# Performance work log

Hardware: AMD Instinct MI355X
Metric: run time of the kernel (lower is better)

## Reference

```python
import math
import jax, jax.numpy as jnp
from jax import lax
import numpy as np

D_MODEL = 1024
BATCH = 16
SEQ = 256
DEPTH = 4
DEC_BATCH = 8
DEC_SEQ = 4096
PAST_LEN = 256

GRID_W = 64
HEAD_DIM = 64
N_EVEN = (DEPTH + 1) // 2
N_ODD = DEPTH // 2
H_A = D_MODEL // (2 * HEAD_DIM)
WIN_R = 8
WIN_C = 16
H_B = D_MODEL // (2 * HEAD_DIM)
DK_B = HEAD_DIM
DV_B = HEAD_DIM
GLA_RANK = 16
GLA_TAU = 16.0
H_C = D_MODEL // (2 * HEAD_DIM)
KV_C = H_C // 4
WIN_1D = 128
ROPE_BASE = 10000.0
H_D = D_MODEL // (2 * HEAD_DIM)
DK_D = HEAD_DIM
DV_D = HEAD_DIM
SHORT_CONV = 3
CHUNK = 64
Q_BLOCK = 128
D_FF = ((8 * D_MODEL // 3 + 127) // 128) * 128
FFN_CONV = 3
EPS = 1e-6
EV_SIZES = (H_A * HEAD_DIM, H_A * HEAD_DIM, H_A * HEAD_DIM, H_B * DK_B, H_B * DK_B, H_B * DV_B, 2 * GLA_RANK, H_B * DV_B)
OD_SIZES = (H_C * HEAD_DIM, KV_C * HEAD_DIM, KV_C * HEAD_DIM, H_D * DK_D, H_D * DK_D, H_D * DV_D, 2 * H_D, 2 * H_D, H_D * DV_D)
EV_IN = sum(EV_SIZES)
OD_IN = sum(OD_SIZES)
EV_OUT = H_A * HEAD_DIM + H_B * DV_B
OD_OUT = H_C * HEAD_DIM + H_D * DV_D
F32 = jnp.float32


def rmsnorm(x, g):
    xf = x.astype(F32)
    y = xf * lax.rsqrt(jnp.mean(xf * xf, axis=-1, keepdims=True) + EPS)
    return (y * g.astype(F32)).astype(x.dtype)


def l2norm(x):
    return x * lax.rsqrt(jnp.sum(x * x, axis=-1, keepdims=True) + EPS)


def split_cols(p, sizes):
    cuts = [int(s) for s in np.cumsum(sizes)[:-1]]
    return jnp.split(p, cuts, axis=-1)


def adaln(cond, w, b):
    return jnp.split(jax.nn.silu(cond) @ w + b, 6, axis=-1)


def modulate(h, shift, scale):
    return h * (1.0 + scale) + shift


def dwconv(x, w):
    K = w.shape[0]
    T = x.shape[1]
    pad = K // 2
    xp = jnp.pad(x, ((0, 0), (pad, pad), (0, 0)))
    out = xp[:, 0:T] * w[0]
    for i in range(1, K):
        out = out + xp[:, i:i + T] * w[i]
    return out


def softmax_sink(s, sink):
    if sink is None:
        return jax.nn.softmax(s, axis=-1)
    m = jnp.maximum(jnp.max(s, axis=-1, keepdims=True), sink)
    e = jnp.exp(s - m)
    return e / (jnp.sum(e, axis=-1, keepdims=True) + jnp.exp(sink - m))


def axial_rope(x):
    T = x.shape[1]
    t = jnp.arange(T)
    half = HEAD_DIM // 2
    quarter = half // 2
    inv = 1.0 / (ROPE_BASE ** (jnp.arange(quarter, dtype=F32) / quarter))

    def rot(xa, pos):
        ang = pos.astype(F32)[:, None] * inv[None, :]
        cos = jnp.cos(ang)[None, :, None, :]
        sin = jnp.sin(ang)[None, :, None, :]
        x1, x2 = xa[..., :quarter], xa[..., quarter:]
        return jnp.concatenate([x1 * cos - x2 * sin, x1 * sin + x2 * cos], axis=-1)

    xf = x.astype(F32)
    out = jnp.concatenate([rot(xf[..., :half], t // GRID_W), rot(xf[..., half:], t % GRID_W)], axis=-1)
    return out.astype(x.dtype)


def dense_attn(q, k, v, sink):
    B, Tq, Hq, Dh = q.shape
    Hk = k.shape[1]
    G = Hq // Hk
    nb = Tq // Q_BLOCK
    qb = q.reshape(B, nb, Q_BLOCK, Hk, G, Dh).swapaxes(0, 1)
    sk = None if sink is None else sink.astype(F32).reshape(Hk, G, 1, 1)
    scale = Dh ** -0.5

    def one(qblk):
        s = jnp.einsum('bqkgd,bksd->bkgqs', qblk, k).astype(F32) * scale
        p = softmax_sink(s, sk).astype(v.dtype)
        return jnp.einsum('bkgqs,bksd->bqkgd', p, v)

    o = lax.map(one, qb)
    return o.swapaxes(0, 1).reshape(B, Tq, Hq, Dh)


def neighborhood_attn(q, k, v, rpb, ck, cv):
    B, T, H, Dh = q.shape
    R = T // GRID_W
    kr = min(WIN_R, R)
    kc = WIN_C
    qg = q.reshape(B, R, GRID_W, H, Dh)
    kg = k.reshape(B, R, GRID_W, H, Dh)
    vg = v.reshape(B, R, GRID_W, H, Dh)
    col = jnp.arange(GRID_W)
    col_idx = jnp.clip(col - kc // 2, 0, GRID_W - kc)[:, None] + jnp.arange(kc)[None, :]
    dc = col_idx - col[:, None] + (WIN_C - 1)
    scale = Dh ** -0.5
    rpb32 = rpb.astype(F32)

    def one(i):
        r0 = jnp.clip(i - kr // 2, 0, R - kr)
        kb = lax.dynamic_slice_in_dim(kg, r0, kr, axis=1)[:, :, col_idx]
        vb = lax.dynamic_slice_in_dim(vg, r0, kr, axis=1)[:, :, col_idx]
        qi = lax.dynamic_index_in_dim(qg, i, axis=1, keepdims=False)
        dr = r0 + jnp.arange(kr) - i + (WIN_R - 1)
        bias = rpb32[:, dr[None, :, None], dc[:, None, :]]
        s_loc = jnp.einsum('bwhd,brwchd->bhwrc', qi, kb).astype(F32) * scale + bias
        s_loc = s_loc.reshape(B, H, GRID_W, kr * kc)
        s_ctx = jnp.einsum('bwhd,bhld->bhwl', qi, ck).astype(F32) * scale
        p = jax.nn.softmax(jnp.concatenate([s_loc, s_ctx], axis=-1), axis=-1).astype(v.dtype)
        p_loc = p[..., :kr * kc].reshape(B, H, GRID_W, kr, kc)
        return (jnp.einsum('bhwrc,brwchd->bwhd', p_loc, vb)
                + jnp.einsum('bhwl,bhld->bwhd', p[..., kr * kc:], cv))

    o = lax.map(one, jnp.arange(R))
    return o.swapaxes(0, 1).reshape(B, T, H, Dh)


def window_attn(q, k, v, sink, ck, cv):
    B, T, Hq, Dh = q.shape
    Hk = k.shape[2]
    G = Hq // Hk
    blk = Q_BLOCK
    nb = T // blk
    pad = ((0, 0), (blk, blk), (0, 0), (0, 0))
    kp = jnp.pad(k, pad)
    vp = jnp.pad(v, pad)
    sk = sink.astype(F32).reshape(1, Hk, G, 1, 1)
    scale = Dh ** -0.5

    def one(n):
        q0 = n * blk
        qn = lax.dynamic_slice_in_dim(q, q0, blk, axis=1).reshape(B, blk, Hk, G, Dh)
        kn = lax.dynamic_slice_in_dim(kp, q0, 3 * blk, axis=1)
        vn = lax.dynamic_slice_in_dim(vp, q0, 3 * blk, axis=1)
        qpos = q0 + jnp.arange(blk)
        kpos = q0 - blk + jnp.arange(3 * blk)
        valid = ((jnp.abs(kpos[None, :] - qpos[:, None]) <= WIN_1D)
                 & (kpos >= 0)[None, :] & (kpos < T)[None, :])
        s_loc = jnp.einsum('bqkgd,bskd->bkgqs', qn, kn).astype(F32) * scale
        s_loc = jnp.where(valid, s_loc, -jnp.inf)
        s_ctx = jnp.einsum('bqkgd,bksd->bkgqs', qn, ck).astype(F32) * scale
        p = softmax_sink(jnp.concatenate([s_loc, s_ctx], axis=-1), sk).astype(v.dtype)
        o = (jnp.einsum('bkgqs,bskd->bqkgd', p[..., :3 * blk], vn)
             + jnp.einsum('bkgqs,bksd->bqkgd', p[..., 3 * blk:], cv))
        return o.reshape(B, blk, Hq, Dh)

    o = lax.map(one, jnp.arange(nb))
    return o.swapaxes(0, 1).reshape(B, T, Hq, Dh)


def gla_scan(q, k, v, g, s0):
    B, T, H, dk = q.shape
    dv = v.shape[-1]
    n = T // CHUNK
    q, k, v, g = [a.reshape(B, n, CHUNK, H, a.shape[-1]) for a in (q, k, v, g)]
    G = jnp.cumsum(g, axis=2)
    G_last = G[:, :, -1:]
    q_t = q * jnp.exp(G)
    k_t = k * jnp.exp(-G)
    k_end = k * jnp.exp(G_last - G)
    causal = jnp.tril(jnp.ones((CHUNK, CHUNK), bool))
    att = jnp.where(causal, jnp.einsum('bnchd,bnshd->bnhcs', q_t, k_t), 0.0)
    o_intra = jnp.einsum('bnhcs,bnshv->bnchv', att, v)
    u = jnp.einsum('bnshd,bnshv->bnhdv', k_end, v)
    decay = jnp.exp(G_last[:, :, 0])

    def step(S, inp):
        d, du = inp
        return d[..., None] * S + du, S

    S_fin, S_start = lax.scan(step, s0, (decay.swapaxes(0, 1), u.swapaxes(0, 1)))
    o_inter = jnp.einsum('bnchd,bnhdv->bnchv', q_t, S_start.swapaxes(0, 1))
    return (o_intra + o_inter).reshape(B, T, H, dv), S_fin


def delta_scan(q, k, v, beta, g, s0):
    B, T, H, dk = q.shape
    dv = v.shape[-1]
    n = T // CHUNK
    blk = lambda a: a.reshape((B, n, CHUNK) + a.shape[2:]).swapaxes(2, 3)
    q, k, v, beta, g = [blk(a) for a in (q, k, v, beta, g)]
    G = jnp.cumsum(g, axis=-1)
    lower = jnp.tril(jnp.ones((CHUNK, CHUNK), bool))
    strict = jnp.tril(jnp.ones((CHUNK, CHUNK), bool), -1)
    diff = G[..., :, None] - G[..., None, :]
    gam = jnp.where(lower, jnp.exp(jnp.where(lower, diff, 0.0)), 0.0)
    k_beta = k * beta[..., None]
    a_mat = jnp.where(strict, jnp.einsum('bnhcd,bnhsd->bnhcs', k_beta, k) * gam, 0.0)
    m_mat = a_mat + jnp.eye(CHUNK, dtype=F32)
    rhs = jnp.concatenate([v * beta[..., None], k_beta * jnp.exp(G)[..., None]], axis=-1)
    sol = lax.linalg.triangular_solve(m_mat, rhs, left_side=True, lower=True, unit_diagonal=True)
    w_val, k_cum = sol[..., :dv], sol[..., dv:]
    a_qk = jnp.einsum('bnhcd,bnhsd->bnhcs', q, k) * gam
    q_g = q * jnp.exp(G)[..., None]
    k_end = k * jnp.exp(G[..., -1:] - G)[..., None]
    d_last = jnp.exp(G[..., -1])

    def step(S, inp):
        aqk, wv, kc, qg, ke, d = inp
        v_new = wv - jnp.einsum('bhcd,bhdv->bhcv', kc, S)
        o = jnp.einsum('bhcd,bhdv->bhcv', qg, S) + jnp.einsum('bhcs,bhsv->bhcv', aqk, v_new)
        S = S * d[..., None, None] + jnp.einsum('bhcd,bhcv->bhdv', ke, v_new)
        return S, o
# ... rest of the reference not shown
```

## Files before the change

kernel.hip:

```cpp
#include <hip/hip_runtime.h>
#include <hip/hip_cooperative_groups.h>
#include <cstdio>
namespace cg = cooperative_groups;

#ifndef MK_MULTI
#define MK_MULTI 0
#endif

#define DI __device__ __forceinline__
#define DN __device__ __noinline__
typedef unsigned short u16;
typedef __attribute__((ext_vector_type(8))) short bf16x8;
typedef __attribute__((ext_vector_type(4))) short s16x4;
typedef __attribute__((ext_vector_type(16))) float f32x16;
#define MFMA(a, b, c) __builtin_amdgcn_mfma_f32_32x32x16_bf16((a), (b), (c), 0, 0, 0)

static constexpr int NP_ = 4096, NT_ = 36864;
static constexpr int EVN = 3616, ODN = 2848;
static constexpr size_t OFF_AK = 37748736, OFF_AV = 41943040, OFF_SB = 46137344, OFF_CK = 48234496, OFF_CV = 49283072, OFF_SD = 50331648;
static constexpr size_t LW = 13500416, WO_UP = 0, WO_DN = 5767168, WO_IN = 8650752, WO_OUT = 12451840;
static constexpr int NPH = 34;
static constexpr int SMEM_BYTES = 80 * 1024;

struct P {
  const float *x_prompt, *x_sample, *cache_a_k, *cache_a_v, *state_b, *cache_c_k, *cache_c_v, *state_d, *c, *c_ctx, *ada_w, *ada_b,
      *norm1_g, *norm2_g, *ffn_up, *ffn_conv, *ffn_down, *ev_w_in, *ev_w_out, *a_rpb, *b_w_g2, *b_b_g, *b_norm_g, *od_w_in, *od_w_out,
      *c_sink, *d_conv, *d_a_log, *d_dt_bias, *d_norm_g, *final_g;
  float* out;
  u16 *hn, *proj, *ot1, *wt;
  float *mods, *rope;
  int* cnt;
  int* flags;
  char* ring;
  unsigned* bar;
};

typedef __attribute__((ext_vector_type(2))) __bf16 bf2_t;
typedef __attribute__((ext_vector_type(2))) float f2_t;
typedef __attribute__((ext_vector_type(4))) unsigned u32x4_t;
DI unsigned pk2(float a, float b) { const f2_t v = {a, b}; return __builtin_bit_cast(unsigned, __builtin_convertvector(v, bf2_t)); }
DI u16 f2bf(float x) { return __builtin_bit_cast(u16, (__bf16)x); }
DI float bf2f(u16 b) { return __uint_as_float(((unsigned)b) << 16); }
DI int crow(int i, int h) { return (i & 3) + 8 * (i >> 2) + 4 * h; }
template <int S> DI bf16x8 packs(const f32x16& x) {
  u32x4_t v;
  v[0] = pk2(x[8 * S], x[8 * S + 1]); v[1] = pk2(x[8 * S + 2], x[8 * S + 3]); v[2] = pk2(x[8 * S + 4], x[8 * S + 5]); v[3] = pk2(x[8 * S + 6], x[8 * S + 7]);
  return __builtin_bit_cast(bf16x8, v);
}
DI bf16x8 ld2x4(const u16* p) {
  s16x4 lo = *(const s16x4*)p, hi = *(const s16x4*)(p + 8);
  return __builtin_shufflevector(lo, hi, 0, 1, 2, 3, 4, 5, 6, 7);
}
DI float siluf(float x) { return x / (1.f + __expf(-x)); }
DI int opq(int x) { asm volatile("" : "+v"(x)); return x; }
DI float shx(float v, int lane, int o) { return __int_as_float(__builtin_amdgcn_ds_bpermute((lane ^ o) << 2, __float_as_int(v))); }
template <class T> DI T* uni(T* q) { return q; }
DI void zero16(f32x16& a) {
#pragma unroll
  for (int i = 0; i < 16; ++i) a[i] = 0.f;
}

DI void prep_phase(const P* __restrict__ gp, char* smem) {
  const P& p = *gp;
  int tid_ = threadIdx.x; asm volatile("" : "+v"(tid_)); const int tid = tid_;
  const int NWT = 4 * (1408 + 704 + 256) + 2 * (928 + 736);
  const int NADA = 384;
  const int total = NWT + NADA + 1;
  for (int item = blockIdx.x; item < total; item += gridDim.x) {
    if (item < NWT) {
      int rem = item; const float* src = nullptr; u16* dst = nullptr; int K = 0, N = 0, NPd = 0;
      for (int l = 0; l < 4; ++l) {
        const int jj = l >> 1; const bool ev = !(l & 1);
        const int nin = ev ? 928 : 736;
        if (rem < 1408) { src = p.ffn_up + (size_t)l * 1024 * 5632; dst = p.wt + l * LW + WO_UP; K = 1024; N = 5632; NPd = 5632; break; }
        rem -= 1408;
        if (rem < 704) { src = p.ffn_down + (size_t)l * 2816 * 1024; dst = p.wt + l * LW + WO_DN; K = 2816; N = 1024; NPd = 1024; break; }
        rem -= 704;
        if (rem < nin) { src = ev ? p.ev_w_in + (size_t)jj * 1024 * EVN : p.od_w_in + (size_t)jj * 1024 * ODN; dst = p.wt + l * LW + WO_IN; K = 1024; N = ev ? EVN : ODN; NPd = ev ? 3712 : 2944; break; }
        rem -= nin;
        if (rem < 256) { src = (ev ? p.ev_w_out : p.od_w_out) + (size_t)jj * 1024 * 1024; dst = p.wt + l * LW + WO_OUT; K = 1024; N = 1024; NPd = 1024; break; }
        rem -= 256;
      }
      const int ntn = NPd >> 6;
      const int tk = rem / ntn, tn = rem - tk * ntn;
      const int scol0 = (N == 5632) ? ((tn & 1) * 2816 + (tn >> 1) * 64) : tn * 64;
      float* T = (float*)smem;
      __syncthreads();
#pragma unroll
      for (int i = 0; i < 16; ++i) {
        const int k = i * 4 + (tid >> 6), n = tid & 63;
        const int gn = scol0 + n;
        T[k * 65 + n] = (gn < N) ? src[(size_t)(tk * 64 + k) * N + gn] : 0.f;
      }
      __syncthreads();
#pragma unroll
      for (int i = 0; i < 2; ++i) {
        const int q = tid + 256 * i; const int n = q & 63, kc = q >> 6;
        const int pn = tn * 64 + n; const int nt32 = pn >> 5, rr = pn & 31;
        const int kstep = tk * 4 + (kc >> 1), hh = kc & 1;
        bf16x8 w;
#pragma unroll
        for (int j = 0; j < 8; ++j) w[j] = (short)f2bf(T[(kc * 8 + j) * 65 + n]);
        *(bf16x8*)(dst + ((size_t)(nt32 * (K >> 4) + kstep) * 64 + hh * 32 + rr) * 8) = w;
      }
    } else if (item < NWT + NADA) {
      const int it = item - NWT; const int l = it / 96, cgp = it - l * 96; const int n0 = cgp * 64;
      float* sc = (float*)smem;
      float* red = sc + 9 * 1024;
      __syncthreads();
      for (int idx = tid; idx < 9 * 1024; idx += 256) {
        const int ci = idx >> 10, k = idx & 1023;
        const float x = ci < 8 ? p.c[ci * 1024 + k] : p.c_ctx[k];
        sc[idx] = x / (1.f + expf(-x));
      }
      __syncthreads();
      const int wave = tid >> 6, lane = tid & 63;
      float acc[9];
#pragma unroll
      for (int ci = 0; ci < 9; ++ci) acc[ci] = 0.f;
      const float* wp = p.ada_w + ((size_t)l * 1024 + wave * 256) * 6144 + n0 + lane;
#pragma unroll 8
      for (int k = 0; k < 256; ++k) {
        const float wv = wp[(size_t)k * 6144];
#pragma unroll
        for (int ci = 0; ci < 9; ++ci) acc[ci] += sc[ci * 1024 + wave * 256 + k] * wv;
      }
#pragma unroll
      for (int ci = 0; ci < 9; ++ci) red[(wave * 9 + ci) * 64 + lane] = acc[ci];
      __syncthreads();
      for (int idx = tid; idx < 576; idx += 256) {
        const int ci = idx >> 6, col = idx & 63;
        const float s = red[(0 * 9 + ci) * 64 + col] + red[(1 * 9 + ci) * 64 + col] + red[(2 * 9 + ci) * 64 + col] + red[(3 * 9 + ci) * 64 + col];
        p.mods[(size_t)(l * 9 + ci) * 6144 + n0 + col] = s + p.ada_b[l * 6144 + n0 + col];
      }
    } else {
      if (tid < 8) p.cnt[tid] = 0;
      for (int i = tid; i < 8 * 8320; i += 256) p.flags[i] = 0;
      for (int idx = tid; idx < 1024; idx += 256) {
        const int pos = idx >> 4, fi = idx & 15;
        const float inv = powf(10000.f, -(float)fi / 16.f);
        const float ang = (float)pos * inv;
        p.rope[idx * 2] = cosf(ang); p.rope[idx * 2 + 1] = sinf(ang);
      }
    }
  }
}

DI void norm_phase(const P* __restrict__ gp, int l, int which, bool first, bool fin) {
  const P& p = *gp;
  int tid_ = threadIdx.x; asm volatile("" : "+v"(tid_)); const int tid = tid_, lane = tid & 63, wave = tid >> 6;
  for (int item = blockIdx.x; item < NT_ / 8; item += gridDim.x) {
    float4 v[2][4];
    float ss[2];
#pragma unroll
    for (int u = 0; u < 2; ++u) {
      const int tok = item * 8 + u * 4 + wave;
      const float* src = first ? (tok < NP_ ? p.x_prompt + (size_t)tok * 1024 : p.x_sample + (size_t)(tok - NP_) * 1024) : p.out + (size_t)tok * 1024;
#pragma unroll
      for (int i = 0; i < 4; ++i) v[u][i] = ((const float4*)src)[lane + 64 * i];
    }
#pragma unroll
    for (int u = 0; u < 2; ++u) {
      float a = 0.f;
#pragma unroll
      for (int i = 0; i < 4; ++i) a += v[u][i].x * v[u][i].x + v[u][i].y * v[u][i].y + v[u][i].z * v[u][i].z + v[u][i].w * v[u][i].w;
#pragma unroll
      for (int o = 32; o >= 1; o >>= 1) a += shx(a, lane, o);
      ss[u] = a;
    }
#pragma unroll
    for (int u = 0; u < 2; ++u) {
      const int tok = item * 8 + u * 4 + wave;
      const float rstd = rsqrtf(ss[u] * (1.f / 1024.f) + 1e-6f);
      if (fin) {
#pragma unroll
        for (int i = 0; i < 4; ++i) {
          const float4 g = ((const float4*)p.final_g)[lane + 64 * i];
          float4 y; y.x = v[u][i].x * rstd * g.x; y.y = v[u][i].y * rstd * g.y; y.z = v[u][i].z * rstd * g.z; y.w = v[u][i].w * rstd * g.w;
          ((float4*)(p.out + (size_t)tok * 1024))[lane + 64 * i] = y;
        }
      } else {
        const int ci = tok < NP_ ? 8 : (tok - NP_) >> 12;
        const float* md = p.mods + (size_t)(l * 9 + ci) * 6144 + which * 3072;
        const float* gpp = (which ? p.norm2_g : p.norm1_g) + l * 1024;
#pragma unroll
        for (int i = 0; i < 4; ++i) {
          const float4 g = ((const float4*)gpp)[lane + 64 * i];
          const float4 sh = ((const float4*)md)[lane + 64 * i];
          const float4 sc = ((const float4*)(md + 1024))[lane + 64 * i];
          ushort4 o;
          o.x = f2bf(v[u][i].x * rstd * g.x * (1.f + sc.x) + sh.x);
          o.y = f2bf(v[u][i].y * rstd * g.y * (1.f + sc.y) + sh.y);
          o.z = f2bf(v[u][i].z * rstd * g.z * (1.f + sc.z) + sh.z);
          o.w = f2bf(v[u][i].w * rstd * g.w * (1.f + sc.w) + sh.w);
          ((ushort4*)(p.hn + (size_t)tok * 1024))[lane + 64 * i] = o;
          if (first) ((float4*)(p.out + (size_t)tok * 1024))[lane + 64 * i] = v[u][i];
        }
      }
    }
  }
}

DI uint4 ldsel(const u16* pv, const u16* safe, unsigned ok) {
  uint4 t = *(const uint4*)(ok ? pv : safe);
  if (!ok) { t.x = 0; t.y = 0; t.z = 0; t.w = 0; }
  return t;
}
enum { EPI_PROJ = 0, EPI_RES = 1, EPI_FFN = 2 };

template <int EPI>
DI void gemm_phase(const P* __restrict__ gp, int l, char* smem, const u16* __restrict__ A, int lda, const u16* __restrict__ B, int ldb, int K, int MT,
                   int NTn, int gsel) {
  const P& p = *gp;
  u16* As = (u16*)smem;
  int tid_ = threadIdx.x; asm volatile("" : "+v"(tid_)); const int tid = tid_, lane = tid & 63, wave = tid >> 6, r = lane & 31, h = lane >> 5;
  const int KT = K >> 6;
  const bool even = !(l & 1); const int jj = l >> 1;
  const int ntiles = MT * NTn;
  const int nlb = gridDim.x >> 3, xcd = blockIdx.x & 7, lb = blockIdx.x >> 3;
  for (int it = 0;; ++it) {
    const int g = (it * 8 + xcd) * nlb + lb;
    if (g >= ntiles) break;
    const int SM = nlb >> 3;
    const int band = g / (SM * NTn); const int rem = g - band * SM * NTn;
    const int nt = rem / SM, mt = band * SM + (rem - nt * SM);
    int seqbase = 0, L = 0, tin0 = 0;
    if (EPI == EPI_FFN) {
      if (mt < 48) { const int sq = mt / 3; L = 256; seqbase = sq * 256; tin0 = (mt - sq * 3) * 126; }
      else { const int m2 = mt - 48; const int sq = m2 / 33; L = 4096; seqbase = NP_ + sq * 4096; tin0 = (m2 - sq * 33) * 126; }
    }
    const int row0 = tid >> 3, kc0 = (tid & 7) * 8;
    const long arow0 = (EPI == EPI_FFN) ? (long)seqbase + tin0 - 1 + row0 : (long)mt * 128 + row0;
    const u16* abase = A + arow0 * lda + kc0;
    unsigned avalid = 0;
#pragma unroll
    for (int i = 0; i < 4; ++i) {
      if (EPI == EPI_FFN) { const int ts = tin0 - 1 + row0 + 32 * i; if (ts >= 0 && ts < L) avalid |= 1u << i; }
      else avalid |= 1u << i;
    }
    const u16* bb0 = B + ((size_t)((nt * 4 + wave) * (K >> 4)) * 64 + lane) * 8;
    f32x16 acc[2][2];
#pragma unroll
    for (int a = 0; a < 2; ++a)
#pragma unroll
      for (int b = 0; b < 2; ++b) zero16(acc[a][b]);
#define GLD_A(i, ko) ldsel(abase + (size_t)(32 * (i)) * lda + (ko), A, (avalid >> (i)) & 1u)
#define GLD_BF(dst, kt_) { const u16* q_ = bb0 + (size_t)(kt_) * 2048; \
      dst[0] = *(const bf16x8*)(q_); dst[1] = *(const bf16x8*)(q_ + 512); dst[2] = *(const bf16x8*)(q_ + 1024); dst[3] = *(const bf16x8*)(q_ + 1536); }
    uint4 ra0 = GLD_A(0, 0), ra1 = GLD_A(1, 0), ra2 = GLD_A(2, 0), ra3 = GLD_A(3, 0);
    uint4 sa0 = GLD_A(0, 64), sa1 = GLD_A(1, 64), sa2 = GLD_A(2, 64), sa3 = GLD_A(3, 64);
    bf16x8 bc[4], bn[4];
    GLD_BF(bc, 0);
    GLD_BF(bn, 1);
#define LSTORE(buf, A0, A1, A2, A3) { \
      u16* ad = As + (buf) * 9216 + row0 * 72 + kc0; \
      *(uint4*)(ad) = A0; *(uint4*)(ad + 32 * 72) = A1; *(uint4*)(ad + 64 * 72) = A2; *(uint4*)(ad + 96 * 72) = A3; }
#define COMPUTE(buf, BF, KN) { \
      const u16* Ab = As + (buf) * 9216 + r * 72 + h * 8; \
      const bool more_ = (KN) < KT; const u16* q_ = bb0 + (size_t)(KN) * 2048; \
      _Pragma("unroll") for (int ks = 0; ks < 4; ++ks) { \
        const bf16x8 a0 = *(const bf16x8*)(Ab + ks * 16); \
        const bf16x8 a1 = *(const bf16x8*)(Ab + 32 * 72 + ks * 16); \
        const bf16x8 a2 = *(const bf16x8*)(Ab + 64 * 72 + ks * 16); \
        const bf16x8 a3 = *(const bf16x8*)(Ab + 96 * 72 + ks * 16); \
        acc[0][0] = MFMA(a0, BF[ks], acc[0][0]); acc[0][1] = MFMA(a1, BF[ks], acc[0][1]); \
        acc[1][0] = MFMA(a2, BF[ks], acc[1][0]); acc[1][1] = MFMA(a3, BF[ks], acc[1][1]); \
        if (more_) BF[ks] = *(const bf16x8*)(q_ + ks * 512); } }
    LSTORE(0, ra0, ra1, ra2, ra3);
    ra0 = GLD_A(0, 128); ra1 = GLD_A(1, 128); ra2 = GLD_A(2, 128); ra3 = GLD_A(3, 128);
    __syncthreads();
    for (int kt = 0; kt < KT; kt += 2) {
      COMPUTE(0, bc, kt + 2);
      LSTORE(1, sa0, sa1, sa2, sa3);
      if (kt + 3 < KT) {
        const int ko = (kt + 3) * 64;
        sa0 = GLD_A(0, ko); sa1 = GLD_A(1, ko); sa2 = GLD_A(2, ko); sa3 = GLD_A(3, ko);
      }
      __syncthreads();
      COMPUTE(1, bn, kt + 3);
      if (kt + 2 < KT) {
        LSTORE(0, ra0, ra1, ra2, ra3);
        if (kt + 4 < KT) {
          const int ko = (kt + 4) * 64;
          ra0 = GLD_A(0, ko); ra1 = GLD_A(1, ko); ra2 = GLD_A(2, ko); ra3 = GLD_A(3, ko);
        }
      }
      __syncthreads();
    }
    if (EPI == EPI_PROJ) {
      const int N = even ? EVN : ODN;
#pragma unroll
      for (int tm = 0; tm < 2; ++tm)
#pragma unroll
        for (int tn = 0; tn < 2; ++tn) {
          const int col = nt * 128 + wave * 32 + r;
          if (col < N) {
#pragma unroll
            for (int i = 0; i < 16; ++i) {
              const int row = mt * 128 + (tm * 2 + tn) * 32 + crow(i, h);
              const float v = acc[tm][tn][i];
              p.proj[(size_t)row * N + col] = f2bf(v);
              if (row < NP_) {
                const int b = row >> 8, t = row & 255, d = col & 63;
                if (even) {
                  if (col >= 512 && col < 1536) {
                    const int wh = (col - 512) >> 9, hh = ((col - 512) >> 6) & 7;
                    p.out[(wh ? OFF_AV : OFF_AK) + ((size_t)(((b * 2 + jj) * 8 + hh) * 256 + t)) * 64 + d] = v;
                  }
                } else {
                  if (col >= 512 && col < 768) {
                    const int wh = (col - 512) >> 7, kv = ((col - 512) >> 6) & 1;
                    p.out[(wh ? OFF_CV : OFF_CK) + ((size_t)(((b * 2 + jj) * 2 + kv) * 256 + t)) * 64 + d] = v;
                  }
                }
              }
            }
          }
        }
    } else if (EPI == EPI_RES) {
#pragma unroll
      for (int tm = 0; tm < 2; ++tm)
#pragma unroll
        for (int tn = 0; tn < 2; ++tn) {
          const int col = nt * 128 + wave * 32 + r;
#pragma unroll
          for (int i = 0; i < 16; ++i) {
            const int row = mt * 128 + (tm * 2 + tn) * 32 + crow(i, h);
            const int ci = row < NP_ ? 8 : (row - NP_) >> 12;
            const float g = p.mods[(size_t)(l * 9 + ci) * 6144 + gsel * 1024 + col];
            float* xp = p.out + (size_t)row * 1024 + col;
            *xp = *xp + g * acc[tm][tn][i];
          }
        }
    } else {
      __syncthreads();
      float* U = (float*)smem;
#pragma unroll
      for (int tm = 0; tm < 2; ++tm)
#pragma unroll
        for (int tn = 0; tn < 2; ++tn)
#pragma unroll
          for (int i = 0; i < 16; ++i) U[((tm * 2 + tn) * 32 + crow(i, h)) * 132 + wave * 32 + r] = acc[tm][tn][i];
      __syncthreads();
      const float* cw = p.ffn_conv + (size_t)l * 3 * 5632;
      const int f = tid & 63, rg = tid >> 6; const int fg = nt * 64 + f;
      const float wa0 = cw[fg], wa1 = cw[5632 + fg], wa2 = cw[2 * 5632 + fg];
      const float wg0 = cw[2816 + fg], wg1 = cw[5632 + 2816 + fg], wg2 = cw[2 * 5632 + 2816 + fg];
      u16* act = p.proj;
      {
        const int rbeg = 1 + 32 * rg, rend = rg == 3 ? 126 : 32 * rg + 32;
        float ap = U[(rbeg - 1) * 132 + f], ac = U[rbeg * 132 + f];
        float gp_ = U[(rbeg - 1) * 132 + 64 + f], gc = U[rbeg * 132 + 64 + f];
        for (int rr = rbeg; rr <= rend; ++rr) {
          const int ts = tin0 - 1 + rr;
          if (ts >= L) break;
          const float an = U[(rr + 1) * 132 + f], gn = U[(rr + 1) * 132 + 64 + f];
          const float a = wa0 * ap + wa1 * ac + wa2 * an;
          const float g = wg0 * gp_ + wg1 * gc + wg2 * gn;
          act[(size_t)(seqbase + ts) * 2816 + fg] = f2bf(a * siluf(g));
          ap = ac; ac = an; gp_ = gc; gc = gn;
        }
      }
      __syncthreads();
    }
  }
}

template <int MODE>
DI void attn_item(const P* __restrict__ gp, int jj, int it, char* smem) {
  const P& p = *gp;
  const u16* projp = uni(p.proj); u16* hnp = uni(p.hn); const float* ropep = uni(p.rope);
  u16* Ks = (u16*)smem; u16* Vt = Ks + 64 * 72; float* rpb_s = (float*)(Vt + 64 * 72);
  int tid_ = threadIdx.x; asm volatile("" : "+v"(tid_)); const int tid = tid_, lane = tid & 63, wave = tid >> 6, r = lane & 31, h = lane >> 5;
  constexpr bool EVENL = (MODE == 0 || MODE == 1);
  constexpr bool LAT = (MODE == 1 || MODE == 3);
  constexpr int PS = EVENL ? EVN : ODN;
  int b, hq, qb, tokbase;
  if (!LAT) { b = it >> 4; hq = (it >> 1) & 7; qb = it & 1; tokbase = b * 256; }
  else { b = it >> 8; hq = (it >> 5) & 7; qb = it & 31; tokbase = NP_ + b * 4096; }
  const int hk = EVENL ? hq : (hq >> 2);
  const int kcol = 512 + hk * 64, vcol = (EVENL ? 1024 : 640) + hk * 64, qcol = hq * 64;
  const int tq = qb * 128 + wave * 32 + r;
  const size_t qtok = (size_t)tokbase + tq;
  __syncthreads();
  if (MODE == 1) { for (int i = tid; i < 465; i += 256) rpb_s[i] = p.a_rpb[(size_t)(jj * 8 + hq) * 465 + i]; }
  bf16x8 qf[4];
#pragma unroll
  for (int s = 0; s < 4; ++s) qf[s] = *(const bf16x8*)(projp + qtok * PS + qcol + 16 * s + 8 * h);
  if (MODE == 3) {
    const int prow = tq >> 6, pcol = tq & 63;
#pragma unroll
    for (int half = 0; half < 2; ++half) {
      const int pos = half ? pcol : prow;
#pragma unroll
      for (int j = 0; j < 8; ++j) {
        const float cs = ropep[(pos * 16 + 8 * h + j) * 2], sn = ropep[(pos * 16 + 8 * h + j) * 2 + 1];
        const float x1 = bf2f((u16)qf[2 * half][j]), x2 = bf2f((u16)qf[2 * half + 1][j]);
        qf[2 * half][j] = (short)f2bf(x1 * cs - x2 * sn);
        qf[2 * half + 1][j] = (short)f2bf(x1 * sn + x2 * cs);
      }
    }
  }
  float m_run = -1e30f, l_run = 0.f;
  if (MODE == 2 || MODE == 3) { m_run = p.c_sink[jj * 8 + hq]; l_run = h == 0 ? 1.f : 0.f; }
  f32x16 ot[2]; zero16(ot[0]); zero16(ot[1]);
  int loc0 = 0, nloc = 0;
  if (MODE == 1) {
    const int qi0 = 2 * qb;
    const int rlo = min(max(qi0 - 4, 0), 56), rhi = min(max(qi0 + 1 - 4, 0), 56) + 7;
    loc0 = rlo; nloc = rhi - rlo + 1;
  } else if (MODE == 3) {
    loc0 = max(0, 2 * qb - 2); nloc = min(63, 2 * qb + 3) - loc0 + 1;
  }
  const int qi = tq >> 6, qw = tq & 63;
  const int r0w = min(max(qi - 4, 0), 56), c0w = min(max(qw - 8, 0), 48);
  const int key = tid >> 2, seg = tid & 3;
  for (int kb = 0; kb < 4 + nloc; ++kb) {
    const bool isctx = kb < 4;
    const int blk = isctx ? kb : loc0 + kb - 4;
    __syncthreads();
    {
      float kf[16], vf[16];
      if (LAT && isctx) {
        const float* kc = (MODE == 1) ? p.cache_a_k + ((size_t)((b * 2 + jj) * 8 + hk)) * 16384 : p.cache_c_k + ((size_t)((b * 2 + jj) * 2 + hk)) * 16384;
        const float* vc = (MODE == 1) ? p.cache_a_v + ((size_t)((b * 2 + jj) * 8 + hk)) * 16384 : p.cache_c_v + ((size_t)((b * 2 + jj) * 2 + hk)) * 16384;
        const float4* kp4 = (const float4*)(kc + (size_t)(blk * 64 + key) * 64 + seg * 16);
        const float4* vp4 = (const float4*)(vc + (size_t)(blk * 64 + key) * 64 + seg * 16);
#pragma unroll
        for (int e = 0; e < 4; ++e) {
          const float4 a = kp4[e], c = vp4[e];
          kf[4 * e] = a.x; kf[4 * e + 1] = a.y; kf[4 * e + 2] = a.z; kf[4 * e + 3] = a.w;
          vf[4 * e] = c.x; vf[4 * e + 1] = c.y; vf[4 * e + 2] = c.z; vf[4 * e + 3] = c.w;
        }
      } else {
        const u16* rowp = projp + ((size_t)tokbase + blk * 64 + key) * PS;
        const bf16x8 k0 = *(const bf16x8*)(rowp + kcol + seg * 16), k1 = *(const bf16x8*)(rowp + kcol + seg * 16 + 8);
        const bf16x8 v0 = *(const bf16x8*)(rowp + vcol + seg * 16), v1 = *(const bf16x8*)(rowp + vcol + seg * 16 + 8);
#pragma unroll
        for (int e = 0; e < 8; ++e) { kf[e] = bf2f((u16)k0[e]); kf[8 + e] = bf2f((u16)k1[e]); vf[e] = bf2f((u16)v0[e]); vf[8 + e] = bf2f((u16)v1[e]); }
        if (MODE == 3) {
          const bf16x8 p0 = *(const bf16x8*)(rowp + kcol + (seg ^ 1) * 16), p1 = *(const bf16x8*)(rowp + kcol + (seg ^ 1) * 16 + 8);
          const int pos = (seg & 2) ? key : blk;
#pragma unroll
          for (int e = 0; e < 16; ++e) {
            const float pr = bf2f((u16)(e < 8 ? p0[e & 7] : p1[e & 7]));
            const float cs = ropep[(pos * 16 + e) * 2], sn = ropep[(pos * 16 + e) * 2 + 1];
            kf[e] = (seg & 1) ? (pr * sn + kf[e] * cs) : (kf[e] * cs - pr * sn);
          }
        }
      }
      bf16x8 o0, o1;
#pragma unroll
      for (int e = 0; e < 8; ++e) { o0[e] = (short)f2bf(kf[e]); o1[e] = (short)f2bf(kf[8 + e]); }
      *(bf16x8*)(Ks + key * 72 + seg * 16) = o0;
      *(bf16x8*)(Ks + key * 72 + seg * 16 + 8) = o1;
#pragma unroll
      for (int e = 0; e < 16; ++e) Vt[(seg * 16 + e) * 72 + key] = f2bf(vf[e]);
    }
    __syncthreads();
    bool active = true;
    if (MODE == 1 && !isctx) active = (blk >= r0w && blk < r0w + 8);
    if (active) {
      f32x16 st[2]; zero16(st[0]); zero16(st[1]);
#pragma unroll
      for (int kt = 0; kt < 2; ++kt)
#pragma unroll
        for (int s = 0; s < 4; ++s) {
          const bf16x8 a = *(const bf16x8*)(Ks + (kt * 32 + r) * 72 + 16 * s + 8 * h);
          st[kt] = MFMA(a, qf[s], st[kt]);
        }
      float mx = m_run;
#pragma unroll
      for (int kt = 0; kt < 2; ++kt)
#pragma unroll
        for (int i = 0; i < 16; ++i) {
          float s = st[kt][i] * 0.125f;
          const int kk = kt * 32 + crow(i, h);
          if (MODE == 1 && !isctx) {
            const bool ok = (kk >= c0w && kk < c0w + 16);
            s = ok ? s + rpb_s[(blk - qi + 7) * 31 + (kk - qw + 15)] : -1e30f;
          }
          if (MODE == 3 && !isctx) {
            const int dlt = blk * 64 + kk - tq;
            s = (dlt <= 128 && dlt >= -128) ? s : -1e30f;
          }
          st[kt][i] = s;
          mx = fmaxf(mx, s);
        }
      mx = fmaxf(mx, shx(mx, lane, 32));
      const float alpha = __expf(m_run - mx);
      m_run = mx;
      float ps = 0.f;
#pragma unroll
      for (int kt = 0; kt < 2; ++kt)
#pragma unroll
        for (int i = 0; i < 16; ++i) { const float pv = __expf(st[kt][i] - mx); st[kt][i] = pv; ps += pv; }
      l_run = l_run * alpha + ps;
#pragma unroll
      for (int dt = 0; dt < 2; ++dt)
#pragma unroll
        for (int i = 0; i < 16; ++i) ot[dt][i] *= alpha;
#pragma unroll
// ... 442 lines not shown
      const int tid = opq(tid0);
      const int c = tid >> 2, sg = tid & 3;
      const int tok = tokof(cid, step, c);
      u16* dst = (dir ? p.ot1 + (size_t)tok * 512 + hh * 64 : p.hn + (size_t)tok * 1024 + 512 + hh * 64) + sg * 16;
      bf16x8 w0, w1;
#pragma unroll
      for (int e = 0; e < 8; ++e) { w0[e] = (short)f2bf(At[c * 68 + sg * 16 + e]); w1[e] = (short)f2bf(At[c * 68 + sg * 16 + 8 + e]); }
      *(bf16x8*)dst = w0; *(bf16x8*)(dst + 8) = w1;
    }
  }
  {const int tid = opq(tid0), lane = tid & 63, wave = __builtin_amdgcn_readfirstlane(tid >> 6), r = lane & 31, h = lane >> 5, vh = wave & 1; (void)r; (void)h; (void)vh; (void)lane;
  if (wave < 2 && !cid.lat) {
#pragma unroll
    for (int dt = 0; dt < 2; ++dt)
#pragma unroll
      for (int i = 0; i < 16; ++i) p.out[OFF_SD + sidx + (dt * 32 + crow(i, h)) * 64 + vh * 32 + r] = S[dt][i];
  }
}
}

DI void mixer_phase(const P* __restrict__ gp, int l, char* smem, int fs = 0) {
  const P& p = *gp;
  const bool even = !(l & 1); const int jj = l >> 1;
  const bool teams = gridDim.x >= 512;
  if (teams) {
    const int bid = blockIdx.x;
    const int K = 3;
    if (bid < 128 * (K + 1)) {
      if (bid < 128) { if (even) gla_chain<2>(gp, jj, bid, smem, 0, 1, fs); else delta_chain<2>(gp, jj, bid, smem, 0, 1, fs); }
      else { const int ch = (bid - 128) & 127, k = (bid - 128) >> 7; if (even) gla_chain<1>(gp, jj, ch, smem, k, K, fs); else delta_chain<1>(gp, jj, ch, smem, k, K, fs); }
    }
  }
  const int first = teams ? 128 : 0;
  const int total = 384 + 2048 + 256;
  int* s_item = (int*)(smem + SMEM_BYTES - 16);
  int* cntp = uni(p.cnt) + l + 4 * fs;
  for (;;) {
    __syncthreads();
    if (opq(threadIdx.x) == 0) *s_item = atomicAdd(cntp, 1) + first;
    __syncthreads();
    const int item = __builtin_amdgcn_readfirstlane(*s_item);
    if (item >= total) break;
    if (item < 384) { if (even) gla_chain<0>(gp, jj, item, smem, 0, 1); else delta_chain<0>(gp, jj, item, smem, 0, 1); }
    else if (item < 384 + 2048) { if (even) attn_item<1>(gp, jj, item - 384, smem); else attn_item<3>(gp, jj, item - 384, smem); }
    else { if (even) attn_item<0>(gp, jj, item - 384 - 2048, smem); else attn_item<2>(gp, jj, item - 384 - 2048, smem); }
  }
}

DI void finalize_phase(const P* __restrict__ gp, int l) {
  const P& p = *gp;
  const bool even = !(l & 1); const int jj = l >> 1;
  int tid_ = threadIdx.x; asm volatile("" : "+v"(tid_)); const int tid = tid_;
  const int tk = tid >> 5, hh = (tid >> 2) & 7, sg = tid & 3;
  const int PS = even ? EVN : ODN; const int zcol = even ? 3104 : 2336;
  for (int item = blockIdx.x; item < NT_ / 8; item += gridDim.x) {
    const size_t tok = (size_t)item * 8 + tk;
    u16* a = p.hn + tok * 1024 + 512 + hh * 64 + sg * 16;
    const u16* bsrc = p.ot1 + tok * 512 + hh * 64 + sg * 16;
    const u16* zs = p.proj + tok * PS + zcol + hh * 64 + sg * 16;
    float o[16]; float ss = 0.f;
#pragma unroll
    for (int hf = 0; hf < 2; ++hf) {
      const bf16x8 x0 = *(const bf16x8*)(a + hf * 8), x1 = *(const bf16x8*)(bsrc + hf * 8);
#pragma unroll
      for (int e = 0; e < 8; ++e) { const float v = bf2f((u16)x0[e]) + bf2f((u16)x1[e]); o[hf * 8 + e] = v; ss += v * v; }
    }
    ss += shx(ss, tid & 63, 1); ss += shx(ss, tid & 63, 2);
    const float rstd = rsqrtf(ss * (1.f / 64.f) + 1e-6f);
    const float* ng = even ? p.b_norm_g + jj * 512 + hh * 64 + sg * 16 : p.d_norm_g + jj * 64 + sg * 16;
#pragma unroll
    for (int hf = 0; hf < 2; ++hf) {
      const bf16x8 z = *(const bf16x8*)(zs + hf * 8);
      bf16x8 w;
#pragma unroll
      for (int e = 0; e < 8; ++e) { const float zz = bf2f((u16)z[e]); w[e] = (short)f2bf(o[hf * 8 + e] * rstd * ng[hf * 8 + e] * siluf(zz)); }
      *(bf16x8*)(a + hf * 8) = w;
    }
  }
}


#define XB_TMO      128
#define XB_XCNT(j)  (256  + 64 * (j))
#define XB_XSUB(j)  (1280 + 64 * (j))
#define XB_XGEN(j)  (2304 + 64 * (j))
#define XB_TOP      3328
#define XB_TOPGEN   3392
#define XCD_BAR_WORDS 3456
#define XB_SPIN_CAP (1u << 18)
#define LAS __attribute__((address_space(3)))
DI unsigned xb_ld(unsigned* q)              { return __hip_atomic_load(q, __ATOMIC_RELAXED, __HIP_MEMORY_SCOPE_AGENT); }
DI unsigned xb_add(unsigned* q, unsigned v) { return __hip_atomic_fetch_add(q, v, __ATOMIC_RELAXED, __HIP_MEMORY_SCOPE_AGENT); }
DI unsigned xb_xcc_id() { return (unsigned)__builtin_amdgcn_s_getreg((3 << 11) | 20) & 0xFu; }
#define XB_SPIN(cond, bar) do { unsigned _sp = 0; while (cond) { __builtin_amdgcn_s_sleep(1); \
    if ((++_sp & 255u) == 0u) { if (xb_ld(&(bar)[XB_TMO])) break; if (_sp > XB_SPIN_CAP) { atomicAdd(&(bar)[XB_TMO], 1u); break; } } } } while (0)
struct XcdBarrier { unsigned* bar; unsigned x; volatile LAS unsigned* st; };
DI XcdBarrier xcd_barrier_post(unsigned* bar, volatile LAS unsigned* st) {
  XcdBarrier b; b.bar = bar; b.x = xb_xcc_id(); b.st = st;
  if (threadIdx.x == 0) (void)xb_add(&bar[XB_XCNT(b.x)], 1u);
  return b;
}
DI void xcd_barrier_complete(unsigned* bar, unsigned x, unsigned& nloc, unsigned& nx) {
  const unsigned G = gridDim.x * gridDim.y * gridDim.z;
  unsigned sum, cnt, mine, sp = 0u;
  for (;;) {
    sum = 0u; cnt = 0u; mine = 0u;
#pragma unroll
    for (unsigned j = 0; j < 16; ++j) { const unsigned c = xb_ld(&bar[XB_XCNT(j)]); sum += c; cnt += (c > 0u) ? 1u : 0u; mine = (j == x) ? c : mine; }
    if (sum == G) break;
    __builtin_amdgcn_s_sleep(1);
    if ((++sp & 255u) == 0u) { if (xb_ld(&bar[XB_TMO])) break; if (sp > XB_SPIN_CAP) { atomicAdd(&bar[XB_TMO], 1u); break; } }
  }
  nloc = mine > 0u ? mine : 1u; nx = cnt > 0u ? cnt : 1u;
}
DI void xcd_barrier(const XcdBarrier& b) {
  asm volatile("s_waitcnt vmcnt(0)" ::: "memory");
  __syncthreads();
  if (threadIdx.x == 0) {
    unsigned* bar = b.bar;
    __builtin_amdgcn_s_waitcnt(0);
    unsigned nloc = b.st[0], nx = b.st[1];
    if (nloc == 0u) { xcd_barrier_complete(bar, b.x, nloc, nx); b.st[0] = nloc; b.st[1] = nx; }
    const unsigned old = xb_add(&bar[XB_XSUB(b.x)], 1u);
    const unsigned gen = old / nloc;
    if (old + 1u == (gen + 1u) * nloc) {
      __builtin_amdgcn_fence(__ATOMIC_RELEASE, "agent");
      asm volatile("s_waitcnt vmcnt(0)" ::: "memory");
      const unsigned og = xb_add(&bar[XB_TOP], 1u);
      const unsigned tg = og / nx;
      if (og + 1u == (tg + 1u) * nx) xb_add(&bar[XB_TOPGEN], 1u);
      else XB_SPIN(xb_ld(&bar[XB_TOPGEN]) == tg, bar);
      __builtin_amdgcn_fence(__ATOMIC_ACQUIRE, "agent");
      xb_add(&bar[XB_XGEN(b.x)], 1u);
      asm volatile("s_waitcnt vmcnt(0)" ::: "memory");
    } else {
      XB_SPIN(xb_ld(&bar[XB_XGEN(b.x)]) == gen, bar);
      __builtin_amdgcn_fence(__ATOMIC_ACQUIRE, "agent");
      asm volatile("s_waitcnt vmcnt(0)" ::: "memory");
    }
  }
  __syncthreads();
}

DI void run_phase(const P* __restrict__ gp, int ph, char* smem) {
  const P& p = *gp;
  if (ph == 0) { prep_phase(gp, smem); return; }
  if (ph == NPH - 1) { norm_phase(gp, 0, 0, false, true); return; }
  const int l = (ph - 1) >> 3, s = (ph - 1) & 7;
  const bool even = !(l & 1);
  const u16* W = uni(p.wt) + (size_t)l * LW;
  const u16* hnp = uni(p.hn); const u16* projp = uni(p.proj);
  switch (s) {
    case 0: norm_phase(gp, l, 0, l == 0, false); break;
    case 1: gemm_phase<EPI_PROJ>(gp, l, smem, hnp, 1024, W + WO_IN, 1024, 1024, 288, even ? 29 : 23, 0); break;
    case 2: mixer_phase(gp, l, smem); break;
    case 3: finalize_phase(gp, l); break;
    case 4: gemm_phase<EPI_RES>(gp, l, smem, hnp, 1024, W + WO_OUT, 1024, 1024, 288, 8, 2); break;
    case 5: norm_phase(gp, l, 1, false, false); break;
    case 6: gemm_phase<EPI_FFN>(gp, l, smem, hnp, 1024, W + WO_UP, 1024, 1024, 312, 44, 0); break;
    case 7: gemm_phase<EPI_RES>(gp, l, smem, projp, 2816, W + WO_DN, 2816, 2816, 288, 8, 5); break;
  }
}

__global__ void __launch_bounds__(256, 2) mk(P p, P* gpmem, int ph0, int ph1) {
  __shared__ __attribute__((aligned(16))) char smem[SMEM_BYTES];
  const P* gp = &p;
  if (ph1 - ph0 > 1) {
    cg::grid_group grid = cg::this_grid();
    volatile LAS unsigned* xst = (volatile LAS unsigned*)(smem + SMEM_BYTES - 32);
    if (threadIdx.x == 0) { xst[0] = 0u; xst[1] = 0u; }
    __syncthreads();
    const XcdBarrier xbar = xcd_barrier_post(p.bar, xst);
    for (int ph = ph0; ph < ph1; ++ph) {
      run_phase(gp, ph, smem);
      if (ph + 1 < ph1) { if (ph == ph0) grid.sync(); else xcd_barrier(xbar); }
    }
  } else {
    run_phase(gp, ph0, smem);
  }
}

extern "C" void kernel_launch(void* const* d_in, const int* in_sizes, int n_in, void* d_out, int out_size, void* d_ws, size_t ws_size,
                              hipStream_t stream) {
  P p{};
  const float** f = (const float**)&p;
  for (int i = 0; i < 31; ++i) f[i] = (const float*)d_in[i];
  p.out = (float*)d_out;
  char* ws = (char*)d_ws;
  size_t off = 0;
  p.hn = (u16*)(ws + off); off += (size_t)NT_ * 1024 * 2;
  p.proj = (u16*)(ws + off); off += (size_t)NT_ * EVN * 2;
  p.ot1 = (u16*)(ws + off); off += (size_t)NT_ * 512 * 2;
  p.wt = (u16*)(ws + off); off += 4 * LW * 2;
  p.mods = (float*)(ws + off); off += 4 * 9 * 6144 * 4;
  p.rope = (float*)(ws + off); off += 64 * 16 * 2 * 4;
  P* gp = (P*)(ws + off); off += 4096;
  p.cnt = (int*)(ws + off); off += 256;
  p.flags = (int*)(ws + off); off += 8 * 8320 * 4;
  off = (off + 255) & ~(size_t)255;
  p.ring = ws + off; off += (size_t)128 * RING * SLOT_BYTES;
  p.bar = (unsigned*)(ws + off); off += XCD_BAR_WORDS * 4;
  static int grid_blocks = 0;
  if (!grid_blocks) {
    int dev = 0, cus = 0, per_cu = 0;
    hipGetDevice(&dev);
    hipDeviceGetAttribute(&cus, hipDeviceAttributeMultiprocessorCount, dev);
    hipOccupancyMaxActiveBlocksPerMultiprocessor(&per_cu, mk, 256, 0);
    if (per_cu < 1) per_cu = 1;
    if (per_cu > 2) per_cu = 2;
    grid_blocks = cus * per_cu;
  }
#if MK_MULTI
  for (int ph = 0; ph < NPH; ++ph) {
    int a = ph, b = ph + 1;
    hipLaunchKernelGGL(mk, dim3(grid_blocks), dim3(256), 0, stream, p, gp, a, b);
  }
#else
  hipMemsetAsync(p.bar, 0, XCD_BAR_WORDS * 4, stream);
  int ph0 = 0, ph1 = NPH;
  void* args[] = {&p, &gp, &ph0, &ph1};
  hipError_t e = hipLaunchCooperativeKernel((void*)mk, dim3(grid_blocks), dim3(256), args, 0, stream);
  if (e != hipSuccess) fprintf(stderr, "cooperative launch failed: %s (grid %d)\n", hipGetErrorString(e), grid_blocks);
#endif
}
```

Baseline: 10.82 ms.

## Widen GEMM tiles to 128x256 for input projection and FFN-up phases

```diff
diff --git a/kernel.hip b/kernel.hip
--- a/kernel.hip
+++ b/kernel.hip
@@ -18,7 +18,7 @@
 static constexpr int NP_ = 4096, NT_ = 36864;
 static constexpr int EVN = 3616, ODN = 2848;
 static constexpr size_t OFF_AK = 37748736, OFF_AV = 41943040, OFF_SB = 46137344, OFF_CK = 48234496, OFF_CV = 49283072, OFF_SD = 50331648;
-static constexpr size_t LW = 13500416, WO_UP = 0, WO_DN = 5767168, WO_IN = 8650752, WO_OUT = 12451840;
+static constexpr size_t LW = 13631488, WO_UP = 0, WO_DN = 5767168, WO_IN = 8650752, WO_OUT = 12582912;
 static constexpr int NPH = 34;
 static constexpr int SMEM_BYTES = 80 * 1024;
 
@@ -63,7 +63,7 @@
 DI void prep_phase(const P* __restrict__ gp, char* smem) {
   const P& p = *gp;
   int tid_ = threadIdx.x; asm volatile("" : "+v"(tid_)); const int tid = tid_;
-  const int NWT = 4 * (1408 + 704 + 256) + 2 * (928 + 736);
+  const int NWT = 4 * (1408 + 704 + 256) + 2 * (960 + 768);
   const int NADA = 384;
   const int total = NWT + NADA + 1;
   for (int item = blockIdx.x; item < total; item += gridDim.x) {
@@ -71,19 +71,19 @@
       int rem = item; const float* src = nullptr; u16* dst = nullptr; int K = 0, N = 0, NPd = 0;
       for (int l = 0; l < 4; ++l) {
         const int jj = l >> 1; const bool ev = !(l & 1);
-        const int nin = ev ? 928 : 736;
+        const int nin = ev ? 960 : 768;
         if (rem < 1408) { src = p.ffn_up + (size_t)l * 1024 * 5632; dst = p.wt + l * LW + WO_UP; K = 1024; N = 5632; NPd = 5632; break; }
         rem -= 1408;
         if (rem < 704) { src = p.ffn_down + (size_t)l * 2816 * 1024; dst = p.wt + l * LW + WO_DN; K = 2816; N = 1024; NPd = 1024; break; }
         rem -= 704;
-        if (rem < nin) { src = ev ? p.ev_w_in + (size_t)jj * 1024 * EVN : p.od_w_in + (size_t)jj * 1024 * ODN; dst = p.wt + l * LW + WO_IN; K = 1024; N = ev ? EVN : ODN; NPd = ev ? 3712 : 2944; break; }
+        if (rem < nin) { src = ev ? p.ev_w_in + (size_t)jj * 1024 * EVN : p.od_w_in + (size_t)jj * 1024 * ODN; dst = p.wt + l * LW + WO_IN; K = 1024; N = ev ? EVN : ODN; NPd = ev ? 3840 : 3072; break; }
         rem -= nin;
         if (rem < 256) { src = (ev ? p.ev_w_out : p.od_w_out) + (size_t)jj * 1024 * 1024; dst = p.wt + l * LW + WO_OUT; K = 1024; N = 1024; NPd = 1024; break; }
         rem -= 256;
       }
       const int ntn = NPd >> 6;
       const int tk = rem / ntn, tn = rem - tk * ntn;
-      const int scol0 = (N == 5632) ? ((tn & 1) * 2816 + (tn >> 1) * 64) : tn * 64;
+      const int scol0 = (N == 5632) ? (((tn >> 1) & 1) * 2816 + (tn >> 2) * 128 + (tn & 1) * 64) : tn * 64;
       float* T = (float*)smem;
       __syncthreads();
 #pragma unroll
@@ -208,7 +208,7 @@
 }
 enum { EPI_PROJ = 0, EPI_RES = 1, EPI_FFN = 2 };
 
-template <int EPI>
+template <int EPI, int WN>
 DI void gemm_phase(const P* __restrict__ gp, int l, char* smem, const u16* __restrict__ A, int lda, const u16* __restrict__ B, int ldb, int K, int MT,
                    int NTn, int gsel) {
   const P& p = *gp;
@@ -238,20 +238,24 @@
       if (EPI == EPI_FFN) { const int ts = tin0 - 1 + row0 + 32 * i; if (ts >= 0 && ts < L) avalid |= 1u << i; }
       else avalid |= 1u << i;
     }
-    const u16* bb0 = B + ((size_t)((nt * 4 + wave) * (K >> 4)) * 64 + lane) * 8;
-    f32x16 acc[2][2];
-#pragma unroll
-    for (int a = 0; a < 2; ++a)
-#pragma unroll
-      for (int b = 0; b < 2; ++b) zero16(acc[a][b]);
+    const u16* bb0 = B + ((size_t)((nt * 4 + wave) * WN * (K >> 4)) * 64 + lane) * 8;
+    const size_t bts = (size_t)(K >> 4) * 512;
+    f32x16 acc[4][WN];
+#pragma unroll
+    for (int a = 0; a < 4; ++a)
+#pragma unroll
+      for (int b = 0; b < WN; ++b) zero16(acc[a][b]);
 #define GLD_A(i, ko) ldsel(abase + (size_t)(32 * (i)) * lda + (ko), A, (avalid >> (i)) & 1u)
 #define GLD_BF(dst, kt_) { const u16* q_ = bb0 + (size_t)(kt_) * 2048; \
-      dst[0] = *(const bf16x8*)(q_); dst[1] = *(const bf16x8*)(q_ + 512); dst[2] = *(const bf16x8*)(q_ + 1024); dst[3] = *(const bf16x8*)(q_ + 1536); }
+      _Pragma("unroll") for (int ni_ = 0; ni_ < WN; ++ni_) { \
+        dst[ni_][0] = *(const bf16x8*)(q_ + ni_ * bts); dst[ni_][1] = *(const bf16x8*)(q_ + ni_ * bts + 512); \
+        dst[ni_][2] = *(const bf16x8*)(q_ + ni_ * bts + 1024); dst[ni_][3] = *(const bf16x8*)(q_ + ni_ * bts + 1536); } }
     uint4 ra0 = GLD_A(0, 0), ra1 = GLD_A(1, 0), ra2 = GLD_A(2, 0), ra3 = GLD_A(3, 0);
-    uint4 sa0 = GLD_A(0, 64), sa1 = GLD_A(1, 64), sa2 = GLD_A(2, 64), sa3 = GLD_A(3, 64);
-    bf16x8 bc[4], bn[4];
+    uint4 sa0, sa1, sa2, sa3;
+    if (WN == 1) { sa0 = GLD_A(0, 64); sa1 = GLD_A(1, 64); sa2 = GLD_A(2, 64); sa3 = GLD_A(3, 64); }
+    bf16x8 bc[WN][4], bn[WN][4];
     GLD_BF(bc, 0);
-    GLD_BF(bn, 1);
+    if (WN == 1) GLD_BF(bn, 1);
 #define LSTORE(buf, A0, A1, A2, A3) { \
       u16* ad = As + (buf) * 9216 + row0 * 72 + kc0; \
       *(uint4*)(ad) = A0; *(uint4*)(ad + 32 * 72) = A1; *(uint4*)(ad + 64 * 72) = A2; *(uint4*)(ad + 96 * 72) = A3; }
@@ -263,9 +267,11 @@
         const bf16x8 a1 = *(const bf16x8*)(Ab + 32 * 72 + ks * 16); \
         const bf16x8 a2 = *(const bf16x8*)(Ab + 64 * 72 + ks * 16); \
         const bf16x8 a3 = *(const bf16x8*)(Ab + 96 * 72 + ks * 16); \
-        acc[0][0] = MFMA(a0, BF[ks], acc[0][0]); acc[0][1] = MFMA(a1, BF[ks], acc[0][1]); \
-        acc[1][0] = MFMA(a2, BF[ks], acc[1][0]); acc[1][1] = MFMA(a3, BF[ks], acc[1][1]); \
-        if (more_) BF[ks] = *(const bf16x8*)(q_ + ks * 512); } }
+        _Pragma("unroll") for (int ni_ = 0; ni_ < WN; ++ni_) { \
+          acc[0][ni_] = MFMA(a0, BF[ni_][ks], acc[0][ni_]); acc[1][ni_] = MFMA(a1, BF[ni_][ks], acc[1][ni_]); \
+          acc[2][ni_] = MFMA(a2, BF[ni_][ks], acc[2][ni_]); acc[3][ni_] = MFMA(a3, BF[ni_][ks], acc[3][ni_]); } \
+        if (more_) { _Pragma("unroll") for (int ni_ = 0; ni_ < WN; ++ni_) BF[ni_][ks] = *(const bf16x8*)(q_ + ni_ * bts + ks * 512); } } }
+    if (WN == 1) {
     LSTORE(0, ra0, ra1, ra2, ra3);
     ra0 = GLD_A(0, 128); ra1 = GLD_A(1, 128); ra2 = GLD_A(2, 128); ra3 = GLD_A(3, 128);
     __syncthreads();
@@ -287,17 +293,34 @@
       }
       __syncthreads();
     }
+    } else {
+      LSTORE(0, ra0, ra1, ra2, ra3);
+      ra0 = GLD_A(0, 64); ra1 = GLD_A(1, 64); ra2 = GLD_A(2, 64); ra3 = GLD_A(3, 64);
+      __syncthreads();
+      for (int kt = 0; kt < KT; kt += 2) {
+        COMPUTE(0, bc, kt + 1);
+        LSTORE(1, ra0, ra1, ra2, ra3);
+        if (kt + 2 < KT) { const int ko = (kt + 2) * 64; ra0 = GLD_A(0, ko); ra1 = GLD_A(1, ko); ra2 = GLD_A(2, ko); ra3 = GLD_A(3, ko); }
+        __syncthreads();
+        COMPUTE(1, bc, kt + 2);
+        if (kt + 2 < KT) {
+          LSTORE(0, ra0, ra1, ra2, ra3);
+          if (kt + 3 < KT) { const int ko = (kt + 3) * 64; ra0 = GLD_A(0, ko); ra1 = GLD_A(1, ko); ra2 = GLD_A(2, ko); ra3 = GLD_A(3, ko); }
+        }
+        __syncthreads();
+      }
+    }
     if (EPI == EPI_PROJ) {
       const int N = even ? EVN : ODN;
 #pragma unroll
-      for (int tm = 0; tm < 2; ++tm)
-#pragma unroll
-        for (int tn = 0; tn < 2; ++tn) {
-          const int col = nt * 128 + wave * 32 + r;
+      for (int tm = 0; tm < 4; ++tm)
+#pragma unroll
+        for (int tn = 0; tn < WN; ++tn) {
+          const int col = nt * (128 * WN) + wave * (32 * WN) + tn * 32 + r;
           if (col < N) {
 #pragma unroll
             for (int i = 0; i < 16; ++i) {
-              const int row = mt * 128 + (tm * 2 + tn) * 32 + crow(i, h);
+              const int row = mt * 128 + tm * 32 + crow(i, h);
               const float v = acc[tm][tn][i];
               p.proj[(size_t)row * N + col] = f2bf(v);
               if (row < NP_) {
@@ -319,13 +342,13 @@
         }
     } else if (EPI == EPI_RES) {
 #pragma unroll
-      for (int tm = 0; tm < 2; ++tm)
-#pragma unroll
-        for (int tn = 0; tn < 2; ++tn) {
-          const int col = nt * 128 + wave * 32 + r;
+      for (int tm = 0; tm < 4; ++tm)
+#pragma unroll
+        for (int tn = 0; tn < WN; ++tn) {
+          const int col = nt * (128 * WN) + wave * (32 * WN) + tn * 32 + r;
 #pragma unroll
           for (int i = 0; i < 16; ++i) {
-            const int row = mt * 128 + (tm * 2 + tn) * 32 + crow(i, h);
+            const int row = mt * 128 + tm * 32 + crow(i, h);
             const int ci = row < NP_ ? 8 : (row - NP_) >> 12;
             const float g = p.mods[(size_t)(l * 9 + ci) * 6144 + gsel * 1024 + col];
             float* xp = p.out + (size_t)row * 1024 + col;
@@ -333,21 +356,29 @@
           }
         }
     } else {
-      __syncthreads();
       float* U = (float*)smem;
-#pragma unroll
-      for (int tm = 0; tm < 2; ++tm)
-#pragma unroll
-        for (int tn = 0; tn < 2; ++tn)
-#pragma unroll
-          for (int i = 0; i < 16; ++i) U[((tm * 2 + tn) * 32 + crow(i, h)) * 132 + wave * 32 + r] = acc[tm][tn][i];
-      __syncthreads();
       const float* cw = p.ffn_conv + (size_t)l * 3 * 5632;
-      const int f = tid & 63, rg = tid >> 6; const int fg = nt * 64 + f;
-      const float wa0 = cw[fg], wa1 = cw[5632 + fg], wa2 = cw[2 * 5632 + fg];
-      const float wg0 = cw[2816 + fg], wg1 = cw[5632 + 2816 + fg], wg2 = cw[2 * 5632 + 2816 + fg];
       u16* act = p.proj;
-      {
+#pragma unroll
+      for (int ps = 0; ps < WN; ++ps) {
+        __syncthreads();
+        if (WN == 1) {
+#pragma unroll
+          for (int tm = 0; tm < 4; ++tm)
+#pragma unroll
+            for (int i = 0; i < 16; ++i) U[(tm * 32 + crow(i, h)) * 132 + wave * 32 + r] = acc[tm][0][i];
+        } else if ((wave & 1) == ps) {
+#pragma unroll
+          for (int tm = 0; tm < 4; ++tm)
+#pragma unroll
+            for (int tn = 0; tn < WN; ++tn)
+#pragma unroll
+              for (int i = 0; i < 16; ++i) U[(tm * 32 + crow(i, h)) * 132 + (wave >> 1) * 64 + tn * 32 + r] = acc[tm][tn][i];
+        }
+        __syncthreads();
+        const int f = tid & 63, rg = tid >> 6; const int fg = nt * (64 * WN) + ps * 64 + f;
+        const float wa0 = cw[fg], wa1 = cw[5632 + fg], wa2 = cw[2 * 5632 + fg];
+        const float wg0 = cw[2816 + fg], wg1 = cw[5632 + 2816 + fg], wg2 = cw[2 * 5632 + 2816 + fg];
         const int rbeg = 1 + 32 * rg, rend = rg == 3 ? 126 : 32 * rg + 32;
         float ap = U[(rbeg - 1) * 132 + f], ac = U[rbeg * 132 + f];
         float gp_ = U[(rbeg - 1) * 132 + 64 + f], gc = U[rbeg * 132 + 64 + f];
@@ -1096,13 +1127,13 @@
   const u16* hnp = uni(p.hn); const u16* projp = uni(p.proj);
   switch (s) {
     case 0: norm_phase(gp, l, 0, l == 0, false); break;
-    case 1: gemm_phase<EPI_PROJ>(gp, l, smem, hnp, 1024, W + WO_IN, 1024, 1024, 288, even ? 29 : 23, 0); break;
+    case 1: gemm_phase<EPI_PROJ, 2>(gp, l, smem, hnp, 1024, W + WO_IN, 1024, 1024, 288, even ? 15 : 12, 0); break;
     case 2: mixer_phase(gp, l, smem); break;
     case 3: finalize_phase(gp, l); break;
-    case 4: gemm_phase<EPI_RES>(gp, l, smem, hnp, 1024, W + WO_OUT, 1024, 1024, 288, 8, 2); break;
+    case 4: gemm_phase<EPI_RES, 1>(gp, l, smem, hnp, 1024, W + WO_OUT, 1024, 1024, 288, 8, 2); break;
     case 5: norm_phase(gp, l, 1, false, false); break;
-    case 6: gemm_phase<EPI_FFN>(gp, l, smem, hnp, 1024, W + WO_UP, 1024, 1024, 312, 44, 0); break;
-    case 7: gemm_phase<EPI_RES>(gp, l, smem, projp, 2816, W + WO_DN, 2816, 2816, 288, 8, 5); break;
+    case 6: gemm_phase<EPI_FFN, 2>(gp, l, smem, hnp, 1024, W + WO_UP, 1024, 1024, 312, 22, 0); break;
+    case 7: gemm_phase<EPI_RES, 1>(gp, l, smem, projp, 2816, W + WO_DN, 2816, 2816, 288, 8, 5); break;
   }
 }
 
```

New measurement: 10.41 ms. -3.7%, faster.
